# Kernel tuning notes

Hardware: AMD Instinct MI355X
Metric: run time of the kernel (lower is better)

Reference implementation:

```python
"""Hybrid bidirectional encoder layer (parallel head groups: chunked gMLP spatial gating + bidirectional RWKV-7 time mixing), memory cross-attention and a gated ConvFFN, applied with the same weights to two request groups.

Inputs:  x_prompt (BATCH, SEQ, D_MODEL), x_sample (DEC_BATCH, DEC_SEQ, D_MODEL),
         mem_prompt (BATCH, N_MEM, D_MODEL), mem_sample (DEC_BATCH, N_MEM, D_MODEL), weights (leading DEPTH axis).
Outputs: (y_prompt (BATCH, SEQ, D_MODEL), y_sample (DEC_BATCH, DEC_SEQ, D_MODEL)).
"""
import jax, jax.numpy as jnp
from jax import lax

D_MODEL = 4096
BATCH = 4
SEQ = 4096
DEPTH = 1
DEC_BATCH = 4
DEC_SEQ = 2048

MIX_A = D_MODEL // 2
MIX_B = D_MODEL - MIX_A
A_HEADS = 4
A_HEAD_DIM = MIX_A // A_HEADS
CHUNK = 128
B_HEAD_DIM = 64
B_HEADS = MIX_B // B_HEAD_DIM
LORA_W = 128
LORA_A = 128
LORA_G = 512
B_COLS = 3 * MIX_B + LORA_W + LORA_A + LORA_G
IN_COLS = 2 * MIX_A + B_COLS
N_MEM = 256
X_HEADS = 4
X_HEAD_DIM = D_MODEL // X_HEADS
D_FF = 11008
RMS_EPS = 1e-6
LN_EPS = 1e-5
GN_EPS = 64e-5
L2_EPS = 1e-12


def rms_norm(x, g):
    xf = x.astype(jnp.float32)
    y = xf * lax.rsqrt(jnp.mean(xf * xf, axis=-1, keepdims=True) + RMS_EPS)
    return (y * g.astype(jnp.float32)).astype(x.dtype)


def layer_norm(x, g, b, eps):
    xf = x.astype(jnp.float32)
    mu = jnp.mean(xf, axis=-1, keepdims=True)
    var = jnp.mean(jnp.square(xf - mu), axis=-1, keepdims=True)
    return ((xf - mu) * lax.rsqrt(var + eps) * g.astype(jnp.float32) + b.astype(jnp.float32)).astype(x.dtype)


def shift_prev(x):
    return jnp.pad(x, ((0, 0), (1, 0), (0, 0)))[:, :-1]


def shift_next(x):
    return jnp.pad(x, ((0, 0), (0, 1), (0, 0)))[:, 1:]


def chunk_spatial_gating(za, ln_g, ln_b, w_s, b_s):
    u, v = jnp.split(za, 2, axis=-1)
    v = layer_norm(v, ln_g, ln_b, LN_EPS)
    bsz, t, _ = v.shape
    v = v.reshape(bsz, t // CHUNK, CHUNK, A_HEADS, A_HEAD_DIM)
    mixed = jnp.einsum('hpq,bcqhd->bcphd', w_s, v) + b_s.T[None, None, :, :, None]
    return u * mixed.reshape(bsz, t, MIX_A)


def wkv_scan(r, w, k, v, a_neg, b, reverse):
    def step(S, inp):
        r_t, w_t, k_t, v_t, an_t, b_t = inp
        sa = jnp.einsum('bhij,bhj->bhi', S, an_t)
        S = S * w_t[:, :, None, :] + sa[..., None] * b_t[:, :, None, :] + v_t[..., None] * k_t[:, :, None, :]
        return S, jnp.einsum('bhij,bhj->bhi', S, r_t)
    bsz, _, h, n = r.shape
    s0 = jnp.zeros((bsz, h, n, n), jnp.float32)
    xs = tuple(jnp.moveaxis(z, 1, 0) for z in (r, w, k, v, a_neg, b))
    _, ys = lax.scan(step, s0, xs, reverse=reverse)
    return jnp.moveaxis(ys, 0, 1)


def rwkv7_bidir(zb, mu, w0, w_up_decay, a0, w_up_iclr, w_up_gate, k_k, k_a, r_k, gn_g, gn_b):
    zb = zb + mu * (0.5 * (shift_prev(zb) + shift_next(zb)) - zb)
    r, k, v, xw, xa, xg = jnp.split(
        zb, [MIX_B, 2 * MIX_B, 3 * MIX_B, 3 * MIX_B + LORA_W, 3 * MIX_B + LORA_W + LORA_A], axis=-1)
    bsz, t, _ = r.shape
    f32 = jnp.float32

    def heads(z):
        return z.reshape(bsz, t, B_HEADS, B_HEAD_DIM).astype(f32)

    g = jax.nn.sigmoid(xg) @ w_up_gate
    kk = heads(k * k_k)
    kk = kk * lax.rsqrt(jnp.maximum(jnp.sum(kk * kk, axis=-1, keepdims=True), L2_EPS))
    rh, vh = heads(r), heads(v)
    tw = jnp.tanh(xw)
    y = jnp.zeros_like(rh)
    bonus = jnp.zeros_like(rh)
    for d, rev in ((0, False), (1, True)):
        logw = -jax.nn.softplus(-(w0[d] + tw @ w_up_decay[d])) - 0.5
        decay = jnp.exp(-jnp.exp(logw.astype(f32)))
        a = jax.nn.sigmoid(a0[d] + xa @ w_up_iclr[d])
        k_d = k * (1.0 + (a - 1.0) * k_a)
        a_h, k_h = heads(a), heads(k_d)
        y = y + wkv_scan(rh, heads(decay), k_h, vh, -kk, kk * a_h, rev)
        bonus = bonus + jnp.sum(rh * k_h * r_k.astype(f32), axis=-1, keepdims=True) * vh
    mean = jnp.mean(y, axis=-1, keepdims=True)
    var = jnp.mean(jnp.square(y - mean), axis=-1, keepdims=True)
    yn = (y - mean) * lax.rsqrt(var + GN_EPS)
    yn = yn * gn_g.reshape(B_HEADS, B_HEAD_DIM).astype(f32) + gn_b.reshape(B_HEADS, B_HEAD_DIM).astype(f32)
    out = (yn + bonus).reshape(bsz, t, MIX_B).astype(zb.dtype)
    return out * g


def cross_attend(h, mem, w_q, w_kv, w_o):
    bsz, t, _ = h.shape
    q = (h @ w_q).reshape(bsz, t, X_HEADS, X_HEAD_DIM)
    k, v = jnp.split(mem @ w_kv, 2, axis=-1)
    k = k.reshape(bsz, N_MEM, X_HEADS, X_HEAD_DIM)
    v = v.reshape(bsz, N_MEM, X_HEADS, X_HEAD_DIM)
    s = jnp.einsum('bqhd,bkhd->bhqk', q, k).astype(jnp.float32) * (X_HEAD_DIM ** -0.5)
    p = jax.nn.softmax(s, axis=-1).astype(h.dtype)
    o = jnp.einsum('bhqk,bkhd->bqhd', p, v).reshape(bsz, t, D_MODEL)
    return o @ w_o


def conv_ffn(h, w_up, conv_w, conv_b, w_down):
    z = h @ w_up
    zp = jnp.pad(z, ((0, 0), (1, 1), (0, 0)))
    z = conv_w[0] * zp[:, :-2] + conv_w[1] * zp[:, 1:-1] + conv_w[2] * zp[:, 2:] + conv_b
    gate, val = jnp.split(z, 2, axis=-1)
    return (jax.nn.silu(gate) * val) @ w_down


def encoder_layer(x, mem, norm_mix, w_in, mu_shift, ln_v_g, ln_v_b, w_s, b_s, w0, w_up_decay, a0,
                  w_up_iclr, w_up_gate, k_k, k_a, r_k, gn_g, gn_b, w_out, norm_x, norm_mem, w_q, w_kv,
                  w_o, norm_ffn, w_ffn_up, conv_w, conv_b, w_ffn_down):
    z = rms_norm(x, norm_mix) @ w_in
    ya = chunk_spatial_gating(jax.nn.gelu(z[..., :2 * MIX_A]), ln_v_g, ln_v_b, w_s, b_s)
    yb = rwkv7_bidir(z[..., 2 * MIX_A:], mu_shift, w0, w_up_decay, a0, w_up_iclr, w_up_gate,
                     k_k, k_a, r_k, gn_g, gn_b)
    x = x + jnp.concatenate([ya, yb], axis=-1) @ w_out
    x = x + cross_attend(rms_norm(x, norm_x), rms_norm(mem, norm_mem), w_q, w_kv, w_o)
    x = x + conv_ffn(rms_norm(x, norm_ffn), w_ffn_up, conv_w, conv_b, w_ffn_down)
    return x


def trunk(x, mem, layer_params, norm_out):
    for l in range(DEPTH):
        x = encoder_layer(x, mem, *(p[l] for p in layer_params))
    return rms_norm(x, norm_out)


def setup_inputs(seed: int = 0) -> dict:
    key = jax.random.key(seed)
    ks = jax.random.split(key, 40)
    L, D = DEPTH, D_MODEL
    n = lambda i, shape: jax.random.normal(ks[i], shape, jnp.float32)
    u = lambda i, shape, lo, hi: jax.random.uniform(ks[i], shape, jnp.float32, lo, hi)
    return {
        "x_prompt": n(0, (BATCH, SEQ, D)),
        "x_sample": n(1, (DEC_BATCH, DEC_SEQ, D)),
        "mem_prompt": n(2, (BATCH, N_MEM, D)),
        "mem_sample": n(3, (DEC_BATCH, N_MEM, D)),
        "norm_mix": 1.0 + 0.02 * n(4, (L, D)),
        "w_in": n(5, (L, D, IN_COLS)) * D ** -0.5,
        "mu_shift": u(6, (L, B_COLS), 0.0, 1.0),
        "ln_v_g": 1.0 + 0.02 * n(7, (L, MIX_A)),
        "ln_v_b": 0.02 * n(8, (L, MIX_A)),
        "w_s": n(9, (L, A_HEADS, CHUNK, CHUNK)) * CHUNK ** -0.5,
        "b_s": 1.0 + 0.02 * n(10, (L, A_HEADS, CHUNK)),
        "w0": u(11, (L, 2, MIX_B), -6.0, 1.0),
        "w_up_decay": 0.1 * n(12, (L, 2, LORA_W, MIX_B)) * LORA_W ** -0.5,
        "a0": 0.1 * n(13, (L, 2, MIX_B)),
        "w_up_iclr": 0.1 * n(14, (L, 2, LORA_A, MIX_B)) * LORA_A ** -0.5,
        "w_up_gate": n(15, (L, LORA_G, MIX_B)) * LORA_G ** -0.5,
        "k_k": 0.85 + 0.02 * n(16, (L, MIX_B)),
        "k_a": 1.0 + 0.02 * n(17, (L, MIX_B)),
        "r_k": 0.1 * n(18, (L, B_HEADS, B_HEAD_DIM)),
        "gn_g": 1.0 + 0.02 * n(19, (L, MIX_B)),
        "gn_b": 0.02 * n(20, (L, MIX_B)),
        "w_out": n(21, (L, D, D)) * D ** -0.5,
        "norm_x": 1.0 + 0.02 * n(22, (L, D)),
        "norm_mem": 1.0 + 0.02 * n(23, (L, D)),
        "w_q": n(24, (L, D, D)) * D ** -0.5,
        "w_kv": n(25, (L, D, 2 * D)) * D ** -0.5,
        "w_o": n(26, (L, D, D)) * D ** -0.5,
        "norm_ffn": 1.0 + 0.02 * n(27, (L, D)),
        "w_ffn_up": n(28, (L, D, 2 * D_FF)) * D ** -0.5,
        "conv_w": n(29, (L, 3, 2 * D_FF)) * 3 ** -0.5,
        "conv_b": 0.02 * n(30, (L, 2 * D_FF)),
        "w_ffn_down": n(31, (L, D_FF, D)) * D_FF ** -0.5,
        "norm_out": 1.0 + 0.02 * n(32, (D,)),
    }


def reference(x_prompt, x_sample, mem_prompt, mem_sample, norm_mix, w_in, mu_shift, ln_v_g, ln_v_b,
              w_s, b_s, w0, w_up_decay, a0, w_up_iclr, w_up_gate, k_k, k_a, r_k, gn_g, gn_b, w_out,
              norm_x, norm_mem, w_q, w_kv, w_o, norm_ffn, w_ffn_up, conv_w, conv_b, w_ffn_down, norm_out):
    layer_params = (norm_mix, w_in, mu_shift, ln_v_g, ln_v_b, w_s, b_s, w0, w_up_decay, a0, w_up_iclr,
                    w_up_gate, k_k, k_a, r_k, gn_g, gn_b, w_out, norm_x, norm_mem, w_q, w_kv, w_o,
                    norm_ffn, w_ffn_up, conv_w, conv_b, w_ffn_down)
    y_prompt = trunk(x_prompt, mem_prompt, layer_params, norm_out)
    y_sample = trunk(x_sample, mem_sample, layer_params, norm_out)
    return (y_prompt, y_sample)
```

## Files before the change

kernel.hip:

```cpp
#include <hip/hip_runtime.h>
#include <cstdio>
#include <cstdint>

#ifndef I8_LO
#define I8_LO 16
#define I8_HI 40
#endif
#define GAS __attribute__((address_space(1)))
#define LAS __attribute__((address_space(3)))
typedef unsigned short bf16_t;
typedef short bf16x8 __attribute__((ext_vector_type(8)));
typedef float f32x4 __attribute__((ext_vector_type(4)));
typedef float f32x2 __attribute__((ext_vector_type(2)));
typedef unsigned u32x4 __attribute__((ext_vector_type(4)));
typedef unsigned u32x2 __attribute__((ext_vector_type(2)));
typedef int i32x4 __attribute__((ext_vector_type(4)));

constexpr int DM = 4096, MTOK = 24576, NTP = 16384;
constexpr int INC = 11008, DFF = 11008, NUP = 22016;
constexpr int ZB0 = 4096;
constexpr int NH = 32;
constexpr float RMS_EPS = 1e-6f, LN_EPS = 1e-5f, GN_EPS = 64e-5f, L2_EPS = 1e-12f;
constexpr int NPH = 16;
constexpr int UP_EARLY_ITEMS = (64 * (NUP / 32)) * 3 / 8;

constexpr size_t MiB = 1u << 20;
constexpr size_t WS_CTL = 0, CTL_ZERO_BYTES = 1 * MiB;
constexpr size_t WS_WIN = 2 * MiB;
constexpr size_t WS_WOUT = WS_WIN + 86 * MiB;
constexpr size_t WS_WQ = WS_WOUT + 32 * MiB;
constexpr size_t WS_WKV = WS_WQ + 32 * MiB;
constexpr size_t WS_WO = WS_WKV + 64 * MiB;
constexpr size_t WS_WGATE = WS_WO + 32 * MiB;
constexpr size_t WS_WLORA = WS_WGATE + 2 * MiB;
constexpr size_t WS_ALORA = WS_WLORA + 4 * MiB;
constexpr size_t WS_AGATE = WS_ALORA + 12 * MiB;
constexpr size_t WS_ZB = WS_ALORA;
constexpr size_t WS_MEMN = WS_AGATE + 24 * MiB;
constexpr size_t WS_KB = WS_MEMN + 16 * MiB;
constexpr size_t WS_VT = WS_KB + 16 * MiB;
constexpr size_t WS_SB = WS_VT + 16 * MiB;
constexpr size_t WS_H = WS_SB + 6 * MiB;
constexpr size_t WS_C = WS_H + 192 * MiB;
constexpr size_t WS_G = WS_C + 192 * MiB;
constexpr size_t WS_Z = WS_G + 96 * MiB;
constexpr size_t WS_END = WS_Z + 516 * MiB;
static_assert(WS_END <= (size_t)1400 * MiB, "workspace map");
constexpr int CW_BAR = 4096;
constexpr int CW_SS = 16384;
constexpr int CW_LN = CW_SS + 4 * MTOK;
constexpr int CW_ZS = CW_LN + 2 * MTOK;
constexpr int CW_WMAX = CW_ZS + MTOK;
constexpr int CW_RS0 = CW_WMAX + NUP;
constexpr int CW_WMIN = CW_RS0 + MTOK;
static_assert((CW_WMIN + 6144) * 4 <= (int)CTL_ZERO_BYTES, "ctl");

constexpr int RING_BYTES = 131072;
constexpr int XS_OFF = RING_BYTES;
constexpr int MISC_OFF = XS_OFF + 16384;
constexpr int LDS_BYTES = MISC_OFF + 256;
static_assert(LDS_BYTES <= 163840, "LDS");

#define RLX_AGENT __ATOMIC_RELAXED, __HIP_MEMORY_SCOPE_AGENT
#define LDS_WAIT() asm volatile("s_waitcnt lgkmcnt(0)" ::: "memory")
#define VM_WAIT() asm volatile("s_waitcnt vmcnt(0)" ::: "memory")
typedef __bf16 bf16x2v __attribute__((ext_vector_type(2)));
__device__ __forceinline__ unsigned cvt_pk_bf16(float lo, float hi) { return __builtin_bit_cast(unsigned, __builtin_convertvector((f32x2){lo, hi}, bf16x2v)); }
__device__ __forceinline__ float bflo(unsigned u) { return __builtin_bit_cast(float, u << 16); }
__device__ __forceinline__ float bfhi(unsigned u) { return __builtin_bit_cast(float, u & 0xffff0000u); }
__device__ __forceinline__ float bf2f(bf16_t b) { return __builtin_bit_cast(float, ((unsigned)b) << 16); }
__device__ __forceinline__ float fexp(float x) { return __builtin_amdgcn_exp2f(x * 1.4426950408889634f); }
__device__ __forceinline__ float frcp(float x) { return __builtin_amdgcn_rcpf(x); }
__device__ __forceinline__ float sigmoidf_(float x) { return frcp(1.0f + fexp(-x)); }
__device__ __forceinline__ float tanhf_(float x) { return 2.0f * sigmoidf_(2.0f * x) - 1.0f; }
__device__ __forceinline__ float gelu_tanh(float x) { const float u = 0.7978845608028654f * (x + 0.044715f * x * x * x); return x * sigmoidf_(2.0f * u); }
__device__ __forceinline__ f32x4 gelu_tanh4(const f32x4 x) {
    const float C1 = -2.0f * 0.7978845608028654f * 1.4426950408889634f, C2 = C1 * 0.044715f;
// ... 471 lines not shown
                    const int blk = ai * 2 + wr;
                    up[bj] = blk > 0 ? *(const LAS f32x4*)(xs + (((blk - 1)) * 2 + 1) * 256 + bj * HALF + lcol + 4 * n) : (f32x4){0.f, 0.f, 0.f, 0.f};
                    dn[bj] = blk < 3 ? *(const LAS f32x4*)(xs + (((blk + 1)) * 2 + 0) * 256 + bj * HALF + lcol + 4 * n) : (f32x4){0.f, 0.f, 0.f, 0.f};
                }
                f32x4 cz[4][2];
#pragma unroll
                for (int bj = 0; bj < 2; ++bj) {
                    const f32x4 V0 = acc[ai][bj][0][n], V1 = acc[ai][bj][1][n], V2 = acc[ai][bj][2][n], V3 = acc[ai][bj][3][n];
                    f32x4 PV, NX;
#pragma unroll
                    for (int j = 0; j < 4; ++j) { PV[j] = dpp_shr1_old(up[bj][j], V3[j]); NX[j] = dpp_shl1_old(dn[bj][j], V0[j]); }
                    cz[0][bj] = __builtin_elementwise_fma(c2[bj], V1, __builtin_elementwise_fma(c1[bj], V0, __builtin_elementwise_fma(c0[bj], PV, cbv[bj])));
                    cz[1][bj] = __builtin_elementwise_fma(c2[bj], V2, __builtin_elementwise_fma(c1[bj], V1, __builtin_elementwise_fma(c0[bj], V0, cbv[bj])));
                    cz[2][bj] = __builtin_elementwise_fma(c2[bj], V3, __builtin_elementwise_fma(c1[bj], V2, __builtin_elementwise_fma(c0[bj], V1, cbv[bj])));
                    cz[3][bj] = __builtin_elementwise_fma(c2[bj], NX, __builtin_elementwise_fma(c1[bj], V3, __builtin_elementwise_fma(c0[bj], V2, cbv[bj])));
                }
#pragma unroll
                for (int m = 0; m < 4; ++m) {
                    f32x4 sg;
#pragma unroll
                    for (int j = 0; j < 4; ++j) sg[j] = frcp(1.0f + __builtin_amdgcn_exp2f(cz[m][0][j]));
                    const f32x4 o = (cz[m][0] * cz[m][1]) * sg;
                    u32x2 w; w.x = cvt_pk_bf16(o[0], o[1]); w.y = cvt_pk_bf16(o[2], o[3]);
                    *(u32x2*)(Aout + (size_t)(rowb + ai * HALF + m) * DFF + hc0 + 4 * n) = w;
                }
            }
        }
    }
};
}


struct Args { const float* in[33]; float* out; unsigned char* ws; int ph_lo, ph_hi, rep, pad; };
struct Frame { LAS unsigned char* lds; int tid, lane, wave, G, bid; };
constexpr int NWAVES = 8;

template <int MAP> __device__ __forceinline__ void transpose_item(const float* W, int K, int N, bf16_t* WT, const float* g, LAS float* scr, int item, int lane) {
    const int nblk = N / 32, kb = item / nblk, nb = item % nblk, k0 = 64 * kb, n0 = 32 * nb;
    int r0 = n0; if (MAP == 1) { const int c = n0 < DFF ? n0 : n0 - DFF; r0 = 256 * (c >> 7) + (c & 127) + (n0 < DFF ? 0 : 128); }
#pragma unroll 8
    for (int i = 0; i < 32; ++i) { const int kk = 2 * i + (lane >> 5); float v = W[(size_t)(k0 + kk) * N + n0 + (lane & 31)]; if (g) v *= g[k0 + kk]; scr[kk * 33 + (lane & 31)] = v; }
    LDS_WAIT(); asm volatile("" ::: "memory");
    const int c = lane & 7;
#pragma unroll
    for (int j = 0; j < 4; ++j) { const int n = (lane >> 3) + 8 * j; const LAS float* s = scr + (8 * c) * 33 + n;
        u32x4 o; o.x = cvt_pk_bf16(s[0 * 33], s[1 * 33]); o.y = cvt_pk_bf16(s[2 * 33], s[3 * 33]); o.z = cvt_pk_bf16(s[4 * 33], s[5 * 33]); o.w = cvt_pk_bf16(s[6 * 33], s[7 * 33]);
        *(u32x4*)(WT + (size_t)(r0 + n) * K + k0 + 8 * c) = o; }
    LDS_WAIT(); asm volatile("" ::: "memory");
}
template <int MAP> __device__ __forceinline__ void convert_items(const float* W, const int K, const int N, bf16_t* WT, const float* g, LAS float* scr, int it, const int it_end, const int it_stride, const int lane, const int col0 = 0, const int ncols = 0) {
    const int nblk = (ncols ? ncols : N) / 32;
    float va[32];
#define CV_LOAD(IT, V) do { const int kb_ = (IT) / nblk, nb_ = (IT) % nblk; const float* p_ = W + (size_t)(64 * kb_ + (lane >> 5)) * N + col0 + 32 * nb_ + (lane & 31); \
        _Pragma("unroll") for (int i = 0; i < 32; ++i) V[i] = p_[(size_t)(2 * i) * N]; } while (0)
    if (it < it_end) CV_LOAD(it, va);
    while (it < it_end) {
        const int itn = it + it_stride;
        float vb[32];
        if (itn < it_end) CV_LOAD(itn, vb);
        const int kb = it / nblk, nb = it % nblk, k0 = 64 * kb, n0 = col0 + 32 * nb;
        int r0 = n0; if (MAP == 1) { const int c = n0 < DFF ? n0 : n0 - DFF; r0 = 256 * (c >> 7) + (c & 127) + (n0 < DFF ? 0 : 128); }
#pragma unroll
        for (int i = 0; i < 32; ++i) scr[(lane & 31) * 66 + 2 * i + (lane >> 5)] = va[i];
        LDS_WAIT(); asm volatile("" ::: "memory");
        const int c = lane & 7, nn = lane >> 3;
        f32x4 g0 = (f32x4){1.f, 1.f, 1.f, 1.f}, g1 = g0;
        if (g) { g0 = *(const f32x4*)(g + k0 + 8 * c); g1 = *(const f32x4*)(g + k0 + 8 * c + 4); }
#pragma unroll
        for (int j = 0; j < 4; ++j) { const int n = nn + 8 * j; const LAS f32x2* s = (const LAS f32x2*)(scr + n * 66 + 8 * c);
            const f32x2 a = s[0], b = s[1], d = s[2], e = s[3];
            u32x4 o; o.x = cvt_pk_bf16(a[0] * g0[0], a[1] * g0[1]); o.y = cvt_pk_bf16(b[0] * g0[2], b[1] * g0[3]); o.z = cvt_pk_bf16(d[0] * g1[0], d[1] * g1[1]); o.w = cvt_pk_bf16(e[0] * g1[2], e[1] * g1[3]);
            *(u32x4*)(WT + (size_t)(r0 + n) * K + k0 + 8 * c) = o; }
        LDS_WAIT(); asm volatile("" ::: "memory");
#pragma unroll
        for (int i = 0; i < 32; ++i) va[i] = vb[i];
        it = itn;
    }
#undef CV_LOAD
}
__device__ __forceinline__ unsigned pack4_i8(float a, float b, float c, float d) {
    const int ia = (int)__builtin_rintf(a), ib = (int)__builtin_rintf(b), ic = (int)__builtin_rintf(c), id = (int)__builtin_rintf(d);
    return ((unsigned)ia & 255u) | (((unsigned)ib & 255u) << 8) | (((unsigned)ic & 255u) << 16) | ((unsigned)id << 24);
}
__device__ __forceinline__ unsigned pack4_i8c(float a, float b, float c, float d) {
    int ia = (int)__builtin_rintf(a), ib = (int)__builtin_rintf(b), ic = (int)__builtin_rintf(c), id = (int)__builtin_rintf(d);
    ia = ia < -127 ? -127 : (ia > 127 ? 127 : ia); ib = ib < -127 ? -127 : (ib > 127 ? 127 : ib); ic = ic < -127 ? -127 : (ic > 127 ? 127 : ic); id = id < -127 ? -127 : (id > 127 ? 127 : id);
    return ((unsigned)ia & 255u) | (((unsigned)ib & 255u) << 8) | (((unsigned)ic & 255u) << 16) | ((unsigned)id << 24);
}
__device__ __forceinline__ void convert_items_i8(const float* W, const int K, const int N, signed char* WQ, const float* g, const float* wmax, LAS float* scr, int it, const int it_end, const int it_stride, const int lane) {
    const int nblk = N / 32;
    float va[32];
#define CV_LOAD(IT, V) do { const int kb_ = (IT) / nblk, nb_ = (IT) % nblk; const float* p_ = W + (size_t)(64 * kb_ + (lane >> 5)) * N + 32 * nb_ + (lane & 31); \
        _Pragma("unroll") for (int i = 0; i < 32; ++i) V[i] = p_[(size_t)(2 * i) * N]; } while (0)
    if (it < it_end) CV_LOAD(it, va);
    while (it < it_end) {
        const int itn = it + it_stride;
        float vb[32];
        if (itn < it_end) CV_LOAD(itn, vb);
        const int kb = it / nblk, nb = it % nblk, k0 = 64 * kb, n0 = 32 * nb;
        const int c_ = n0 < DFF ? n0 : n0 - DFF; const int r0 = 256 * (c_ >> 7) + (c_ & 127) + (n0 < DFF ? 0 : 128);
#pragma unroll
        for (int i = 0; i < 32; ++i) scr[(lane & 31) * 66 + 2 * i + (lane >> 5)] = va[i];
        LDS_WAIT(); asm volatile("" ::: "memory");
        const int c = lane & 7, nn = lane >> 3;
        const f32x4 g0 = *(const f32x4*)(g + k0 + 8 * c), g1 = *(const f32x4*)(g + k0 + 8 * c + 4);
#pragma unroll
        for (int j = 0; j < 4; ++j) { const int n = nn + 8 * j; const LAS f32x2* s = (const LAS f32x2*)(scr + n * 66 + 8 * c);
            const f32x2 a = s[0], b = s[1], d = s[2], e = s[3];
            const float iw = 127.0f * __builtin_amdgcn_rcpf(fmaxf(wmax[n0 + n], 1e-30f));
            u32x2 o; o.x = pack4_i8(a[0] * g0[0] * iw, a[1] * g0[1] * iw, b[0] * g0[2] * iw, b[1] * g0[3] * iw); o.y = pack4_i8(d[0] * g1[0] * iw, d[1] * g1[1] * iw, e[0] * g1[2] * iw, e[1] * g1[3] * iw);
            *(u32x2*)(WQ + (size_t)(r0 + n) * K + k0 + 8 * c) = o; }
        LDS_WAIT(); asm volatile("" ::: "memory");
#pragma unroll
        for (int i = 0; i < 32; ++i) va[i] = vb[i];
        it = itn;
    }
#undef CV_LOAD
}
__device__ __forceinline__ void rms_row_to_bf16(const float* xrow, const float* g, bf16_t* orow, int lane) {
    const f32x4* xr = (const f32x4*)xrow + 2 * lane;
    f32x4 v[8][2]; float s = 0.f;
#pragma unroll
    for (int j = 0; j < 8; ++j) { v[j][0] = xr[128 * j]; v[j][1] = xr[128 * j + 1];
        s += (v[j][0][0] * v[j][0][0] + v[j][0][1] * v[j][0][1]) + (v[j][0][2] * v[j][0][2] + v[j][0][3] * v[j][0][3]) + (v[j][1][0] * v[j][1][0] + v[j][1][1] * v[j][1][1]) + (v[j][1][2] * v[j][1][2] + v[j][1][3] * v[j][1][3]); }
    const float rs = __builtin_amdgcn_rsqf(wave_sum(s) * (1.f / DM) + RMS_EPS);
#pragma unroll
    for (int j = 0; j < 8; ++j) { const f32x4 g0 = ((const f32x4*)g)[2 * lane + 128 * j], g1 = ((const f32x4*)g)[2 * lane + 128 * j + 1];
        const f32x4 a = v[j][0] * rs * g0, b = v[j][1] * rs * g1;
        u32x4 w; w.x = cvt_pk_bf16(a[0], a[1]); w.y = cvt_pk_bf16(a[2], a[3]); w.z = cvt_pk_bf16(b[0], b[1]); w.w = cvt_pk_bf16(b[2], b[3]);
        ((u32x4*)orow)[lane + 64 * j] = w; }
}

__device__ __forceinline__ void rms_row_to_bf16_q8(const float* xrow, const float* g, bf16_t* orow, signed char* qrow, float* qscale, int lane) {
    const f32x4* xr = (const f32x4*)xrow + 2 * lane;
    f32x4 v[8][2]; float s = 0.f;
#pragma unroll
    for (int j = 0; j < 8; ++j) { v[j][0] = xr[128 * j]; v[j][1] = xr[128 * j + 1];
        s += (v[j][0][0] * v[j][0][0] + v[j][0][1] * v[j][0][1]) + (v[j][0][2] * v[j][0][2] + v[j][0][3] * v[j][0][3]) + (v[j][1][0] * v[j][1][0] + v[j][1][1] * v[j][1][1]) + (v[j][1][2] * v[j][1][2] + v[j][1][3] * v[j][1][3]); }
    const float rs = __builtin_amdgcn_rsqf(wave_sum(s) * (1.f / DM) + RMS_EPS);
    unsigned mxb = 0u;
#pragma unroll
    for (int j = 0; j < 8; ++j) { const f32x4 g0 = ((const f32x4*)g)[2 * lane + 128 * j], g1 = ((const f32x4*)g)[2 * lane + 128 * j + 1];
        v[j][0] = v[j][0] * rs * g0; v[j][1] = v[j][1] * rs * g1;
        u32x4 w; w.x = cvt_pk_bf16(v[j][0][0], v[j][0][1]); w.y = cvt_pk_bf16(v[j][0][2], v[j][0][3]); w.z = cvt_pk_bf16(v[j][1][0], v[j][1][1]); w.w = cvt_pk_bf16(v[j][1][2], v[j][1][3]);
        ((u32x4*)orow)[lane + 64 * j] = w;
        { const u32x4 ua = __builtin_bit_cast(u32x4, v[j][0]) & 0x7fffffffu, ub = __builtin_bit_cast(u32x4, v[j][1]) & 0x7fffffffu;
          const unsigned m0 = ua.x > ua.y ? ua.x : ua.y, m1 = ua.z > ua.w ? ua.z : ua.w, m2 = ub.x > ub.y ? ub.x : ub.y, m3 = ub.z > ub.w ? ub.z : ub.w;
          const unsigned m01 = m0 > m1 ? m0 : m1, m23 = m2 > m3 ? m2 : m3, m4 = m01 > m23 ? m01 : m23; mxb = m4 > mxb ? m4 : mxb; } }
#pragma unroll
    for (int o = 1; o < 64; o <<= 1) { const unsigned t = (unsigned)__shfl_xor((int)mxb, o); mxb = t > mxb ? t : mxb; }
    const float mx = fmaxf(__builtin_bit_cast(float, mxb), 1e-30f), iq = 127.0f * __builtin_amdgcn_rcpf(mx);
#pragma unroll
    for (int j = 0; j < 8; ++j) { u32x2 o; o.x = pack4_i8c(v[j][0][0] * iq, v[j][0][1] * iq, v[j][0][2] * iq, v[j][0][3] * iq); o.y = pack4_i8c(v[j][1][0] * iq, v[j][1][1] * iq, v[j][1][2] * iq, v[j][1][3] * iq);
        ((u32x2*)qrow)[lane + 64 * j] = o; }
    if (lane == 0) *qscale = mx * (1.0f / 127.0f);
}
__device__ __forceinline__ void convert_colblock_i8(const float* W, const int ldw, const int c0, signed char* WQ, float* wmax_out, LAS unsigned char* lds, const int wave, const int lane) {
    LAS unsigned* cm = (LAS unsigned*)(lds + 131072);
    { const float* p = W + (size_t)(512 * wave + (lane >> 5)) * ldw + c0 + (lane & 31); unsigned m = 0u;
#pragma unroll 16
      for (int i = 0; i < 256; ++i) { const unsigned a = __builtin_bit_cast(unsigned, p[(size_t)(2 * i) * ldw]) & 0x7fffffffu; m = a > m ? a : m; }
      const unsigned t = (unsigned)__shfl_xor((int)m, 32); m = t > m ? t : m;
      if (lane < 32) cm[wave * 32 + lane] = m; }
    LDS_WAIT(); __syncthreads();
    if (wave == 0 && lane < 32) { unsigned m = 0u;
#pragma unroll
        for (int w = 0; w < 8; ++w) { const unsigned t = cm[w * 32 + lane]; m = t > m ? t : m; }
        cm[256 + lane] = m; wmax_out[lane] = __builtin_bit_cast(float, m); }
    LDS_WAIT(); __syncthreads();
    LAS float* scr = (LAS float*)(lds + wave * 16384);
    for (int kb = wave; kb < 64; kb += 8) {
        const float* p_ = W + (size_t)(64 * kb + (lane >> 5)) * ldw + c0 + (lane & 31);
        float va[32];
#pragma unroll
        for (int i = 0; i < 32; ++i) va[i] = p_[(size_t)(2 * i) * ldw];
#pragma unroll
        for (int i = 0; i < 32; ++i) scr[(lane & 31) * 66 + 2 * i + (lane >> 5)] = va[i];
        LDS_WAIT(); asm volatile("" ::: "memory");
        const int c = lane & 7, nn = lane >> 3;
#pragma unroll
        for (int j = 0; j < 4; ++j) { const int n = nn + 8 * j; const LAS f32x2* s = (const LAS f32x2*)(scr + n * 66 + 8 * c);
            const f32x2 a = s[0], b = s[1], d = s[2], e = s[3];
            const float iw = 127.0f * __builtin_amdgcn_rcpf(fmaxf(__builtin_bit_cast(float, cm[256 + n]), 1e-30f));
            u32x2 o; o.x = pack4_i8c(a[0] * iw, a[1] * iw, b[0] * iw, b[1] * iw); o.y = pack4_i8c(d[0] * iw, d[1] * iw, e[0] * iw, e[1] * iw);
            *(u32x2*)(WQ + (size_t)n * 4096 + 64 * kb + 8 * c) = o; }
        LDS_WAIT(); asm volatile("" ::: "memory");
    }
    __syncthreads();
}
enum { I_XP = 0, I_XS, I_MP, I_MS, I_NMIX, I_WIN, I_MU, I_LNG, I_LNB, I_WS, I_BS, I_W0, I_WDEC, I_A0, I_WICLR, I_WGATE, I_KK, I_KA, I_RK, I_GNG, I_GNB, I_WOUT, I_NX, I_NMEM, I_WQ, I_WKV, I_WO, I_NFFN, I_WUP, I_CW, I_CB, I_WDOWN, I_NOUT };
// ... 34 lines not shown
    bf16_t* H0 = (bf16_t*)(ws + WS_H); bf16_t* YF = (bf16_t*)(ws + WS_H); bf16_t* X1B = (bf16_t*)(ws + WS_H);
    bf16_t* CAT = (bf16_t*)(ws + WS_C); signed char* WupQ = (signed char*)(ws + WS_C);
    signed char* X2Q = (signed char*)(ws + WS_G);
    float* zsc = (float*)(ctl + CW_ZS); float* wmaxf = (float*)(ctl + CW_WMAX);
    signed char* H0Q = (signed char*)(ws + WS_G);
    signed char* WinQ = (signed char*)(ws + WS_C);
    bf16_t* GB = (bf16_t*)(ws + WS_G); bf16_t* PB = (bf16_t*)(ws + WS_G);
    bf16_t* ZA = (bf16_t*)(ws + WS_Z); bf16_t* ZL = (bf16_t*)(ws + WS_Z + 192 * MiB); bf16_t* ZH = (bf16_t*)(ws + WS_Z + 228 * MiB); bf16_t* ACT = (bf16_t*)(ws + WS_Z);
    bf16_t* LORA = (bf16_t*)ARG_OUT;

    if (IN(0)) {
        LAS float* scr = (LAS float*)(F.lds + F.wave * 16384);
        constexpr int I_IN = 64 * (INC / 32), I_GT = 8 * (2048 / 32);
        for (int cb = (I8_LO - 16) * 8 + F.bid; cb < (I8_HI - 16) * 8; cb += F.G) convert_colblock_i8(ARGIN(I_WIN), INC, ZB0 + 32 * cb, WinQ + (size_t)(32 * cb) * DM, (float*)(ctl + CW_WMIN) + 32 * cb, F.lds, F.wave, F.lane);
        convert_items<0>(ARGIN(I_WIN), DM, INC, Wt_in, nullptr, scr, gw, 64 * (I8_LO * 256 / 32), NGW, F.lane, 0, I8_LO * 256);
        convert_items<0>(ARGIN(I_WIN), DM, INC, Wt_in, nullptr, scr, gw, 64 * ((INC - I8_HI * 256) / 32), NGW, F.lane, I8_HI * 256, INC - I8_HI * 256);
        convert_items<0>(ARGIN(I_WGATE), 512, 2048, Wt_gate, nullptr, scr, gw, I_GT, NGW, F.lane);
        for (int i = F.bid * 512 + F.tid; i < 8192 * 32; i += F.G * 512) {
            const int n = i & 8191, k8 = i >> 13, bq = n >> 11, c = n & 2047, k0 = 8 * k8;
            float f[8];
#pragma unroll
            for (int j = 0; j < 8; ++j) { const int k = k0 + j; float v = 0.f;
                if (bq < 2) { if (k < 128) v = ARGIN(I_WDEC)[((size_t)bq * 128 + k) * 2048 + c]; }
                else { if (k >= 128) v = ARGIN(I_WICLR)[((size_t)(bq - 2) * 128 + (k - 128)) * 2048 + c]; }
                f[j] = v; }
            *(u32x4*)(Wt_lora + (size_t)n * 256 + k0) = pack8(f);
        }
        for (int m = gw; m < MTOK; m += NGW) rms_row_to_bf16_q8(m < NTP ? ARGIN(I_XP) + (size_t)m * DM : ARGIN(I_XS) + (size_t)(m - NTP) * DM, ARGIN(I_NMIX), H0 + (size_t)m * DM, H0Q + (size_t)m * DM, (float*)(ctl + CW_RS0) + m, F.lane);
        for (int m = gw; m < 2048; m += NGW) rms_row_to_bf16(m < 1024 ? ARGIN(I_MP) + (size_t)m * DM : ARGIN(I_MS) + (size_t)(m - 1024) * DM, ARGIN(I_NMEM), memn + (size_t)m * DM, F.lane);
        SEAM(0);
    }
    if (IN(1)) {
        struct SchedZ { const char* A; const char* B; int lda, nT, lo, skip, brow0, G, c;
            __device__ __forceinline__ bool next(int i, pg8::Unit& u) const {
                const long L = (long)i * G + c; if (L >= (long)96 * nT) return false;
                int j; pg8::tile_order((int)L, 96, nT, u.pm, j); u.pn = j < lo ? j : j + skip; u.z = 0; u.pad = 0;
                u.A = A + (size_t)u.pm * 256 * lda * 2; u.B = B + (size_t)(u.pn - brow0) * 256 * lda * 2; return true; } };
        pg8::EpiBf16<1> E{ZA, DM, nullptr, nullptr, (const float*)(ctl + CW_RS0), (const float*)(ctl + CW_WMIN), (float*)(ctl + CW_LN), ZH, ZL};
        {
            SchedZ S8{(const char*)H0Q, (const char*)WinQ, DM / 2, I8_HI - I8_LO, 0, I8_LO, 16, F.G, F.bid};
            pg8::gemm_phase<pg8::EpiBf16<1>, SchedZ, true, true, true>(F.lds, DM / 2, DM / 2, DM / 2, S8, E); }
        SchedZ S{(const char*)H0, (const char*)Wt_in, DM, INC / 256 - (I8_HI - I8_LO), I8_LO, I8_HI - I8_LO, 0, F.G, F.bid};
        pg8::gemm_phase<pg8::EpiBf16<1>, SchedZ, true, true>(F.lds, DM, DM, DM, S, E);
        {
            const int nun = (MTOK / 256) * (INC / 256 - (I8_HI - I8_LO)), rounds = (nun + F.G - 1) / F.G, nbusy = nun - (rounds - 1) * F.G;
            const int nidle = F.G - nbusy;
            LAS float* scr = (LAS float*)(F.lds + F.wave * 16384);
            constexpr int I_SQ = 64 * (DM / 32), I_KV = 64 * (2 * DM / 32);
            const int w0 = (nidle > 0) ? ((F.bid - nbusy) * NWAVES + F.wave) : gw, nw = (nidle > 0) ? nidle * NWAVES : NGW;
            if (nidle == 0 || F.bid >= nbusy) {
                convert_items<0>(ARGIN(I_WOUT), DM, DM, Wt_out, nullptr, scr, w0, I_SQ, nw, F.lane);
                { const float* wq = ARGIN(I_WQ); const float* nx = ARGIN(I_NX);
                  const int t0_ = (nidle > 0) ? (F.bid - nbusy) * 512 + F.tid : F.bid * 512 + F.tid, tn_ = (nidle > 0) ? nidle * 512 : F.G * 512;
                  for (int i = t0_; i < DM * DM / 8; i += tn_) { const float g_ = nx[i >> 9]; const f32x4 a = ((const f32x4*)wq)[2 * i] * g_, b = ((const f32x4*)wq)[2 * i + 1] * g_;
                      u32x4 w; w.x = cvt_pk_bf16(a[0], a[1]); w.y = cvt_pk_bf16(a[2], a[3]); w.z = cvt_pk_bf16(b[0], b[1]); w.w = cvt_pk_bf16(b[2], b[3]); ((u32x4*)WQR)[i] = w; } }
                convert_items<0>(ARGIN(I_WKV), DM, 2 * DM, Wt_kv, nullptr, scr, w0, I_KV, nw, F.lane);
                convert_items<0>(ARGIN(I_WO), DM, DM, Wt_o, nullptr, scr, w0, I_SQ, nw, F.lane);
            }
        }
        SEAM(1);
    }
    if (IN(2)) {
        const float* mu = ARGIN(I_MU);
        {   constexpr int NIT = MTOK * 96; const int stride = F.G * 512;
            for (int base = F.bid * 512 + F.tid; base < NIT; base += 4 * stride) {
                u32x4 C[4], P[4], N[4]; f32x4 M0[4], M1[4];
#pragma unroll
                for (int k = 0; k < 4; ++k) { const int i_ = base + k * stride, i = i_ < NIT ? i_ : NIT - 1; const int row = i / 96, o = i - row * 96;
                    const int s0 = seq_start_of_row(row), T = seq_len_of_row(row), t = row - s0;
                    const bf16_t* zp = ZL + (size_t)row * 768 + 8 * o;
                    C[k] = *(const u32x4*)zp; P[k] = *(const u32x4*)(zp - (t > 0 ? 768 : 0)); N[k] = *(const u32x4*)(zp + (t < T - 1 ? 768 : 0));
                    M0[k] = *(const f32x4*)(mu + 6144 + 8 * o); M1[k] = *(const f32x4*)(mu + 6144 + 8 * o + 4); }
#pragma unroll
                for (int k = 0; k < 4; ++k) { const int i = base + k * stride; const int ic = i < NIT ? i : NIT - 1; const int row = ic / 96, o = ic - row * 96;
                    const int s0 = seq_start_of_row(row), T = seq_len_of_row(row), t = row - s0;
                    float c[8], p[8], n[8]; unpack8(C[k], c);
                    { u32x4 wp = P[k], wn = N[k]; if (!(t > 0)) wp = (u32x4){0u, 0u, 0u, 0u}; if (!(t < T - 1)) wn = (u32x4){0u, 0u, 0u, 0u}; unpack8(wp, p); unpack8(wn, n); }
                    float f[8];
#pragma unroll
                    for (int j = 0; j < 8; ++j) { const float m_ = j < 4 ? M0[k][j & 3] : M1[k][j & 3]; const float v = c[j] + m_ * (0.5f * (p[j] + n[j]) - c[j]);
                        f[j] = o < 16 ? tanhf_(v) : (o < 32 ? v : sigmoidf_(v)); }
                    if (i < NIT) { if (o < 32) *(u32x4*)(A_lora + (size_t)row * 256 + 8 * o) = pack8(f); else *(u32x4*)(A_gate + (size_t)row * 512 + 8 * (o - 32)) = pack8(f); }
                }
            }
        }
        {
            const float* wu = ARGIN(I_WUP); const float* nf = ARGIN(I_NFFN);
            if (F.G != 256)
            for (int it = gw; it < (NUP / 256) * 64; it += NGW) { const int nb = it % (NUP / 256), ks = it / (NUP / 256); unsigned m0 = 0u, m1 = 0u, m2 = 0u, m3 = 0u;
                const float* p = wu + (size_t)(ks * 64) * NUP + 256 * nb + 4 * F.lane;
#pragma unroll 16
                for (int k = 0; k < 64; ++k) { const f32x4 w4 = *(const f32x4*)(p + (size_t)k * NUP); const float g_ = nf[ks * 64 + k];
                    const unsigned b0 = __builtin_bit_cast(unsigned, w4[0] * g_) & 0x7fffffffu, b1 = __builtin_bit_cast(unsigned, w4[1] * g_) & 0x7fffffffu, b2 = __builtin_bit_cast(unsigned, w4[2] * g_) & 0x7fffffffu, b3 = __builtin_bit_cast(unsigned, w4[3] * g_) & 0x7fffffffu;
                    m0 = b0 > m0 ? b0 : m0; m1 = b1 > m1 ? b1 : m1; m2 = b2 > m2 ? b2 : m2; m3 = b3 > m3 ? b3 : m3; }
                unsigned* dst = (unsigned*)(ctl + CW_WMAX) + 256 * nb + 4 * F.lane;
                atomicMax(dst + 0, m0); atomicMax(dst + 1, m1); atomicMax(dst + 2, m2); atomicMax(dst + 3, m3); }
        }
        SEAM(2);
    }
    if (IN(3)) {
        pg8::SchedGrid S{(const char*)A_lora, (const char*)Wt_lora, 256, 256, MTOK / 256, 32, F.G, F.bid};
        pg8::EpiBf16<2> E{LORA, 8192, ARGIN(I_W0), ARGIN(I_A0), nullptr, nullptr, nullptr, nullptr, nullptr};
        pg8::gemm_phase<pg8::EpiBf16<2>, pg8::SchedGrid, true, true>(F.lds, 256, 256, 256, S, E);
        SEAM(3);
    }
    if (IN(4)) {
        constexpr int TC = 16, SM_LD = 136, TR_LD = 40;
// ... 267 lines not shown
        struct SchedKW { const char* KV; const char* WQ; int G, c;
            __device__ __forceinline__ bool next(int i, pg8::Unit& u) const {
                const long L = (long)i * G + c; if (L >= 512) return false;
                const int b = (int)L >> 6, r = (int)L & 63, h = r >> 4, pn = r & 15; u.pm = b * 4 + h; u.pn = pn; u.z = 0; u.pad = 0;
                u.A = KV + ((size_t)(b * 256) * (2 * DM) + h * 1024) * 2; u.B = WQ + ((size_t)(pn * 256) * DM + h * 1024) * 2; return true; } };
        SchedKW S{(const char*)KVB, (const char*)WQR, F.G, F.bid};
        pg8::EpiBf16<0> E{KWt, DM, nullptr, nullptr, nullptr, nullptr, nullptr};
        pg8::gemm_phase<pg8::EpiBf16<0>, SchedKW, true, true>(F.lds, 1024, 2 * DM, DM, S, E);
        {
            struct SchedVW { const char* WO; const char* KV; int G, c;
                __device__ __forceinline__ bool next(int i, pg8::Unit& u) const {
                    if (c < 0) return false;
                    const long L = (long)i * G + c; if (L >= 512) return false;
                    const int b = (int)L >> 6, r = (int)L & 63, pm = r >> 2, h = r & 3; u.pm = b * 16 + pm; u.pn = h; u.z = 0; u.pad = 0;
                    u.A = WO + ((size_t)(pm * 256) * DM + h * 1024) * 2; u.B = KV + ((size_t)(b * 256) * (2 * DM) + DM + h * 1024) * 2; return true; } };
            SchedVW S{(const char*)Wt_o, (const char*)KVB, F.G, F.bid};
            pg8::EpiBf16<0> E{VWt, 1024, nullptr, nullptr, nullptr, nullptr, nullptr};
            pg8::gemm_phase<pg8::EpiBf16<0>, SchedVW, true, true>(F.lds, 1024, DM, 2 * DM, S, E); }
        SEAM(8);
    }
    if (IN(9)) {
        {   struct SchedS { const char* X; const char* KW; int G, c;
                __device__ __forceinline__ bool next(int i, pg8::Unit& u) const {
                    const long L = (long)i * G + c; if (L >= 384) return false;
                    u.pm = (int)L >> 2; u.pn = (int)L & 3; const int b = seq_of_row(u.pm * 256); u.z = b; u.pad = 0;
                    u.A = X + (size_t)u.pm * 256 * DM * 2; u.B = KW + ((size_t)(b * 1024 + u.pn * 256) * DM) * 2; return true; } };
            SchedS S{(const char*)X1B, (const char*)KWt, F.G, F.bid};
            pg8::EpiSoftmax E{PB, xs, ss1};
            pg8::gemm_phase<pg8::EpiSoftmax, SchedS, true, true>(F.lds, DM, DM, DM, S, E); }
        {
            const int n2 = (384 > F.G && 384 <= 2 * F.G) ? 384 - F.G : 0;
            if (n2 && F.bid >= n2) { LAS float* scr = (LAS float*)(F.lds + F.wave * 16384);
                convert_items_i8(ARGIN(I_WUP), DM, NUP, WupQ, ARGIN(I_NFFN), wmaxf, scr, (F.bid - n2) * NWAVES + F.wave, UP_EARLY_ITEMS, (F.G - n2) * NWAVES, F.lane); } }
        SEAM(9);
    }
    if (IN(10)) { }
    if (IN(11)) {
        struct SchedA { const char* P; const char* VW; int G, c;
            __device__ __forceinline__ bool next(int i, pg8::Unit& u) const {
                const long L = (long)i * G + c; if (L >= 1536) return false;
                pg8::tile_order((int)L, 96, 16, u.pm, u.pn); const int b = seq_of_row(u.pm * 256); u.z = b; u.pad = 0;
                u.A = P + (size_t)u.pm * 256 * 1024 * 2; u.B = VW + ((size_t)(b * 4096 + u.pn * 256) * 1024) * 2; return true; } };
        SchedA S{(const char*)PB, (const char*)VWt, F.G, F.bid};
        pg8::EpiRes E{nullptr, nullptr, rep ? (bf16_t*)(ws + WS_Z + 256 * MiB) : X1B, rep ? ssd : ss2};
        pg8::gemm_phase<pg8::EpiRes, SchedA, true, true>(F.lds, 1024, 1024, 1024, S, E);
        if (!rep) {
            LAS float* scr = (LAS float*)(F.lds + F.wave * 16384);
            constexpr int I_UP = 64 * (NUP / 32);
            const int early = (384 > F.G && 384 <= 2 * F.G) ? UP_EARLY_ITEMS : 0;
            convert_items_i8(ARGIN(I_WUP), DM, NUP, WupQ, ARGIN(I_NFFN), wmaxf, scr, early + gw, I_UP, NGW, F.lane); }
        SEAM(11);
    }
    if (IN(12)) {
        for (int row = gw; row < MTOK; row += NGW) {
            const u32x4* xr = (const u32x4*)(X1B + (size_t)row * DM);
            const int prow = (row & ~63) + 16 * (row & 3) + ((row >> 2) & 15);
            float f[8][8]; float mx = 0.f;
#pragma unroll
            for (int j = 0; j < 8; ++j) { unpack8(xr[F.lane + 64 * j], f[j]);
#pragma unroll
                for (int e = 0; e < 8; ++e) mx = fmaxf(mx, fabsf(f[j][e])); }
#pragma unroll
            for (int o = 1; o < 64; o <<= 1) mx = fmaxf(mx, __shfl_xor(mx, o));
            mx = fmaxf(mx, 1e-30f);
            const float iq = 127.0f * __builtin_amdgcn_rcpf(mx);
#pragma unroll
            for (int j = 0; j < 8; ++j) { u32x2 o; o.x = pack4_i8(f[j][0] * iq, f[j][1] * iq, f[j][2] * iq, f[j][3] * iq); o.y = pack4_i8(f[j][4] * iq, f[j][5] * iq, f[j][6] * iq, f[j][7] * iq);
                ((u32x2*)(X2Q + (size_t)prow * DM))[F.lane + 64 * j] = o; }
            if (F.lane == 0) zsc[row] = __builtin_amdgcn_rsqf(ss2[row] * (1.0f / DM) + RMS_EPS) * (mx * (1.0f / 127.0f));
        }
        SEAM(12);
    }
    if (IN(13)) {
        pg8::SchedGrid S{(const char*)X2Q, (const char*)WupQ, DM / 2, DM / 2, MTOK / 256, NUP / 256, F.G, F.bid};
        pg8::EpiUp E{ACT, ZBf, zsc, wmaxf, ARGIN(I_CW), ARGIN(I_CB), xs};
        pg8::gemm_phase<pg8::EpiUp, pg8::SchedGrid, true, true, true>(F.lds, DM / 2, DM / 2, DM / 2, S, E);
        {
            const int nun = (MTOK / 256) * (NUP / 256), rounds = (nun + F.G - 1) / F.G, nbusy = nun - (rounds - 1) * F.G, nidle = F.G - nbusy;
            LAS float* scr = (LAS float*)(F.lds + F.wave * 16384);
            constexpr int I_DN = (DFF / 64) * (DM / 32);
            const int w0 = (nidle > 0) ? ((F.bid - nbusy) * NWAVES + F.wave) : gw, nw = (nidle > 0) ? nidle * NWAVES : NGW;
            if (nidle == 0 || F.bid >= nbusy) convert_items<0>(ARGIN(I_WDOWN), DFF, DM, Wt_down, nullptr, scr, w0, I_DN, nw, F.lane);
        }
        SEAM(13);
    }
    if (IN(14)) {
        const float* cw = ARGIN(I_CW); const float* cb = ARGIN(I_CB);
        for (int it = F.bid * 512 + F.tid; it < 96 * 2 * (DFF / 4); it += F.G * 512) {
            const int oq = it % (DFF / 4), pe = it / (DFF / 4), pm = pe >> 1, e = pe & 1;
            const int row = pm * 256 + (e ? 255 : 0), s0 = seq_start_of_row(row), T = seq_len_of_row(row), t = row - s0;
            const bool okp = e ? true : (t > 0), okn = e ? (t < T - 1) : true;
            const float* zc = ZBf + ((size_t)pm * 4 + (e ? 3 : 0)) * NUP;
            const float* zp = e ? ZBf + ((size_t)pm * 4 + 2) * NUP : (okp ? ZBf + ((size_t)(pm - 1) * 4 + 3) * NUP : zc);
            const float* zn = e ? (okn ? ZBf + ((size_t)(pm + 1) * 4 + 0) * NUP : zc) : ZBf + ((size_t)pm * 4 + 1) * NUP;
            f32x4 cz[2];
#pragma unroll
            for (int bj = 0; bj < 2; ++bj) { const int cc = bj * DFF + 4 * oq;
                f32x4 p_ = *(const f32x4*)(zp + cc), n_ = *(const f32x4*)(zn + cc); const f32x4 c_ = *(const f32x4*)(zc + cc);
                if (!okp) p_ = (f32x4){0.f, 0.f, 0.f, 0.f}; if (!okn) n_ = (f32x4){0.f, 0.f, 0.f, 0.f};
                cz[bj] = *(const f32x4*)(cw + cc) * p_ + *(const f32x4*)(cw + NUP + cc) * c_ + *(const f32x4*)(cw + 2 * NUP + cc) * n_ + *(const f32x4*)(cb + cc); }
            float o[4];
#pragma unroll
            for (int j = 0; j < 4; ++j) o[j] = cz[0][j] * sigmoidf_(cz[0][j]) * cz[1][j];
            *(u32x2*)(ACT + (size_t)row * DFF + 4 * oq) = (u32x2){cvt_pk_bf16(o[0], o[1]), cvt_pk_bf16(o[2], o[3])};
        }
        SEAM(14);
    }
    if (IN(15)) {
        pg8::SchedGrid S{(const char*)ACT, (const char*)Wt_down, DFF, DFF, MTOK / 256, DM / 256, F.G, F.bid};
        pg8::EpiRes E{nullptr, nullptr, rep ? (bf16_t*)(ws + WS_Z + 256 * MiB) : X1B, rep ? ssd : ss3};
        pg8::gemm_phase<pg8::EpiRes, pg8::SchedGrid, true, true>(F.lds, DFF, DFF, DFF, S, E);
        SEAM(15);
    }
    if (IN(16)) {
        const float* g = ARGIN(I_NOUT);
        for (int row = gw; row < MTOK; row += NGW) {
            const float rs = __builtin_amdgcn_rsqf(ss3[row] * (1.f / DM) + RMS_EPS);
            const u32x4* xr = (const u32x4*)(X1B + (size_t)row * DM); f32x4* yr = (f32x4*)(ARG_OUT + (size_t)row * DM);
#pragma unroll 4
            for (int j = 0; j < 8; ++j) { float f[8]; unpack8(xr[F.lane + 64 * j], f); const f32x4 g0 = ((const f32x4*)g)[2 * (F.lane + 64 * j)], g1 = ((const f32x4*)g)[2 * (F.lane + 64 * j) + 1];
                yr[2 * (F.lane + 64 * j)] = (f32x4){f[0], f[1], f[2], f[3]} * rs * g0; yr[2 * (F.lane + 64 * j) + 1] = (f32x4){f[4], f[5], f[6], f[7]} * rs * g1; }
        }
    }
#undef IN
#undef SEAM
}

#ifndef MK_SINGLE
#define MK_SINGLE 1
#endif
extern "C" void kernel_launch(void* const* d_in, const int* in_sizes, int n_in, void* d_out, int out_size, void* d_ws, size_t ws_size, hipStream_t stream) {
    static int grid = 0;
    if (grid == 0) {
        if (n_in != 33 || out_size != MTOK * DM || ws_size < WS_END) { fprintf(stderr, "kernel_launch: unexpected shapes (n_in %d out %d ws %zu, need %zu)\n", n_in, out_size, ws_size, (size_t)WS_END); grid = -1; return; }
        int dev = 0, cus = 0, per_cu = 0;
        if (hipGetDevice(&dev) != hipSuccess || hipDeviceGetAttribute(&cus, hipDeviceAttributeMultiprocessorCount, dev) != hipSuccess) { grid = -1; return; }
        if (hipFuncSetAttribute((const void*)fwd, hipFuncAttributeMaxDynamicSharedMemorySize, LDS_BYTES) != hipSuccess) { fprintf(stderr, "kernel_launch: hipFuncSetAttribute failed\n"); grid = -1; return; }
        if (hipOccupancyMaxActiveBlocksPerMultiprocessor(&per_cu, (const void*)fwd, NWAVES * 64, LDS_BYTES) != hipSuccess || per_cu < 1) fprintf(stderr, "kernel_launch: occupancy query says %d\n", per_cu);
        (void)hipGetLastError();
        grid = cus;
    }
    if (grid < 0) return;
    (void)hipMemsetAsync((char*)d_ws + WS_CTL, 0, CTL_ZERO_BYTES, stream);
    Args a{};
    for (int i = 0; i < 33; ++i) a.in[i] = (const float*)d_in[i];
    a.out = (float*)d_out; a.ws = (unsigned char*)d_ws;
#if MK_SINGLE
    a.ph_lo = 0; a.ph_hi = NPH + 1;
    hipLaunchKernelGGL(fwd, dim3(grid), dim3(NWAVES * 64), LDS_BYTES, stream, a);
#else
    for (int p = 0; p <= NPH; ++p) { a.ph_lo = p; a.ph_hi = p + 1; a.rep = 0; hipLaunchKernelGGL(fwd, dim3(grid), dim3(NWAVES * 64), LDS_BYTES, stream, a);
#ifdef PROBE_MASK2
        if (((PROBE_MASK2) >> p) & 1) { a.rep = 1; hipLaunchKernelGGL(fwd, dim3(grid), dim3(NWAVES * 64), LDS_BYTES, stream, a); }
#endif
    }
#endif
}
```

Before: 8.385 ms.

## Prefetch next rows in norm phases, use nontemporal weight loads, enlarge early up-convert

```diff
diff --git a/kernel.hip b/kernel.hip
--- a/kernel.hip
+++ b/kernel.hip
@@ -22,7 +22,7 @@
 constexpr int NH = 32;
 constexpr float RMS_EPS = 1e-6f, LN_EPS = 1e-5f, GN_EPS = 64e-5f, L2_EPS = 1e-12f;
 constexpr int NPH = 16;
-constexpr int UP_EARLY_ITEMS = (64 * (NUP / 32)) * 3 / 8;
+constexpr int UP_EARLY_ITEMS = (64 * (NUP / 32)) * 6 / 8;
 
 constexpr size_t MiB = 1u << 20;
 constexpr size_t WS_CTL = 0, CTL_ZERO_BYTES = 1 * MiB;
@@ -600,7 +600,7 @@
     const int nblk = (ncols ? ncols : N) / 32;
     float va[32];
 #define CV_LOAD(IT, V) do { const int kb_ = (IT) / nblk, nb_ = (IT) % nblk; const float* p_ = W + (size_t)(64 * kb_ + (lane >> 5)) * N + col0 + 32 * nb_ + (lane & 31); \
-        _Pragma("unroll") for (int i = 0; i < 32; ++i) V[i] = p_[(size_t)(2 * i) * N]; } while (0)
+        _Pragma("unroll") for (int i = 0; i < 32; ++i) V[i] = __builtin_nontemporal_load(p_ + (size_t)(2 * i) * N); } while (0)
     if (it < it_end) CV_LOAD(it, va);
     while (it < it_end) {
         const int itn = it + it_stride;
@@ -639,7 +639,7 @@
     const int nblk = N / 32;
     float va[32];
 #define CV_LOAD(IT, V) do { const int kb_ = (IT) / nblk, nb_ = (IT) % nblk; const float* p_ = W + (size_t)(64 * kb_ + (lane >> 5)) * N + 32 * nb_ + (lane & 31); \
-        _Pragma("unroll") for (int i = 0; i < 32; ++i) V[i] = p_[(size_t)(2 * i) * N]; } while (0)
+        _Pragma("unroll") for (int i = 0; i < 32; ++i) V[i] = __builtin_nontemporal_load(p_ + (size_t)(2 * i) * N); } while (0)
     if (it < it_end) CV_LOAD(it, va);
     while (it < it_end) {
         const int itn = it + it_stride;
@@ -669,7 +669,7 @@
     const f32x4* xr = (const f32x4*)xrow + 2 * lane;
     f32x4 v[8][2]; float s = 0.f;
 #pragma unroll
-    for (int j = 0; j < 8; ++j) { v[j][0] = xr[128 * j]; v[j][1] = xr[128 * j + 1];
+    for (int j = 0; j < 8; ++j) { v[j][0] = __builtin_nontemporal_load(xr + 128 * j); v[j][1] = __builtin_nontemporal_load(xr + 128 * j + 1);
         s += (v[j][0][0] * v[j][0][0] + v[j][0][1] * v[j][0][1]) + (v[j][0][2] * v[j][0][2] + v[j][0][3] * v[j][0][3]) + (v[j][1][0] * v[j][1][0] + v[j][1][1] * v[j][1][1]) + (v[j][1][2] * v[j][1][2] + v[j][1][3] * v[j][1][3]); }
     const float rs = __builtin_amdgcn_rsqf(wave_sum(s) * (1.f / DM) + RMS_EPS);
 #pragma unroll
@@ -683,7 +683,7 @@
     const f32x4* xr = (const f32x4*)xrow + 2 * lane;
     f32x4 v[8][2]; float s = 0.f;
 #pragma unroll
-    for (int j = 0; j < 8; ++j) { v[j][0] = xr[128 * j]; v[j][1] = xr[128 * j + 1];
+    for (int j = 0; j < 8; ++j) { v[j][0] = __builtin_nontemporal_load(xr + 128 * j); v[j][1] = __builtin_nontemporal_load(xr + 128 * j + 1);
         s += (v[j][0][0] * v[j][0][0] + v[j][0][1] * v[j][0][1]) + (v[j][0][2] * v[j][0][2] + v[j][0][3] * v[j][0][3]) + (v[j][1][0] * v[j][1][0] + v[j][1][1] * v[j][1][1]) + (v[j][1][2] * v[j][1][2] + v[j][1][3] * v[j][1][3]); }
     const float rs = __builtin_amdgcn_rsqf(wave_sum(s) * (1.f / DM) + RMS_EPS);
     unsigned mxb = 0u;
@@ -824,7 +824,7 @@
                 convert_items<0>(ARGIN(I_WOUT), DM, DM, Wt_out, nullptr, scr, w0, I_SQ, nw, F.lane);
                 { const float* wq = ARGIN(I_WQ); const float* nx = ARGIN(I_NX);
                   const int t0_ = (nidle > 0) ? (F.bid - nbusy) * 512 + F.tid : F.bid * 512 + F.tid, tn_ = (nidle > 0) ? nidle * 512 : F.G * 512;
-                  for (int i = t0_; i < DM * DM / 8; i += tn_) { const float g_ = nx[i >> 9]; const f32x4 a = ((const f32x4*)wq)[2 * i] * g_, b = ((const f32x4*)wq)[2 * i + 1] * g_;
+                  for (int i = t0_; i < DM * DM / 8; i += tn_) { const float g_ = nx[i >> 9]; const f32x4 a = __builtin_nontemporal_load((const f32x4*)wq + 2 * i) * g_, b = __builtin_nontemporal_load((const f32x4*)wq + 2 * i + 1) * g_;
                       u32x4 w; w.x = cvt_pk_bf16(a[0], a[1]); w.y = cvt_pk_bf16(a[2], a[3]); w.z = cvt_pk_bf16(b[0], b[1]); w.w = cvt_pk_bf16(b[2], b[3]); ((u32x4*)WQR)[i] = w; } }
                 convert_items<0>(ARGIN(I_WKV), DM, 2 * DM, Wt_kv, nullptr, scr, w0, I_KV, nw, F.lane);
                 convert_items<0>(ARGIN(I_WO), DM, DM, Wt_o, nullptr, scr, w0, I_SQ, nw, F.lane);
@@ -1198,12 +1198,21 @@
         SEAM(11);
     }
     if (IN(12)) {
+        u32x4 cur[8]; float s2c = 0.f;
+        if (gw < MTOK) { const u32x4* x0 = (const u32x4*)(X1B + (size_t)gw * DM);
+#pragma unroll
+            for (int j = 0; j < 8; ++j) cur[j] = x0[F.lane + 64 * j];
+            s2c = ss2[gw]; }
         for (int row = gw; row < MTOK; row += NGW) {
-            const u32x4* xr = (const u32x4*)(X1B + (size_t)row * DM);
+            const int nrow = row + NGW < MTOK ? row + NGW : row;
+            const u32x4* xn = (const u32x4*)(X1B + (size_t)nrow * DM); u32x4 nxt[8];
+#pragma unroll
+            for (int j = 0; j < 8; ++j) nxt[j] = xn[F.lane + 64 * j];
+            const float s2n = ss2[nrow], ss2r = s2c;
             const int prow = (row & ~63) + 16 * (row & 3) + ((row >> 2) & 15);
             float f[8][8]; float mx = 0.f;
 #pragma unroll
-            for (int j = 0; j < 8; ++j) { unpack8(xr[F.lane + 64 * j], f[j]);
+            for (int j = 0; j < 8; ++j) { unpack8(cur[j], f[j]);
 #pragma unroll
                 for (int e = 0; e < 8; ++e) mx = fmaxf(mx, fabsf(f[j][e])); }
 #pragma unroll
@@ -1213,7 +1222,10 @@
 #pragma unroll
             for (int j = 0; j < 8; ++j) { u32x2 o; o.x = pack4_i8(f[j][0] * iq, f[j][1] * iq, f[j][2] * iq, f[j][3] * iq); o.y = pack4_i8(f[j][4] * iq, f[j][5] * iq, f[j][6] * iq, f[j][7] * iq);
                 ((u32x2*)(X2Q + (size_t)prow * DM))[F.lane + 64 * j] = o; }
-            if (F.lane == 0) zsc[row] = __builtin_amdgcn_rsqf(ss2[row] * (1.0f / DM) + RMS_EPS) * (mx * (1.0f / 127.0f));
+            if (F.lane == 0) zsc[row] = __builtin_amdgcn_rsqf(ss2r * (1.0f / DM) + RMS_EPS) * (mx * (1.0f / 127.0f));
+#pragma unroll
+            for (int j = 0; j < 8; ++j) cur[j] = nxt[j];
+            s2c = s2n;
         }
         SEAM(12);
     }
@@ -1260,12 +1272,28 @@
     }
     if (IN(16)) {
         const float* g = ARGIN(I_NOUT);
+        f32x4 G0[8], G1[8];
+#pragma unroll
+        for (int j = 0; j < 8; ++j) { G0[j] = ((const f32x4*)g)[2 * (F.lane + 64 * j)]; G1[j] = ((const f32x4*)g)[2 * (F.lane + 64 * j) + 1]; }
+        u32x4 cur[8]; float ssc = 0.f;
+        if (gw < MTOK) { const u32x4* x0 = (const u32x4*)(X1B + (size_t)gw * DM);
+#pragma unroll
+            for (int j = 0; j < 8; ++j) cur[j] = x0[F.lane + 64 * j];
+            ssc = ss3[gw]; }
         for (int row = gw; row < MTOK; row += NGW) {
-            const float rs = __builtin_amdgcn_rsqf(ss3[row] * (1.f / DM) + RMS_EPS);
-            const u32x4* xr = (const u32x4*)(X1B + (size_t)row * DM); f32x4* yr = (f32x4*)(ARG_OUT + (size_t)row * DM);
-#pragma unroll 4
-            for (int j = 0; j < 8; ++j) { float f[8]; unpack8(xr[F.lane + 64 * j], f); const f32x4 g0 = ((const f32x4*)g)[2 * (F.lane + 64 * j)], g1 = ((const f32x4*)g)[2 * (F.lane + 64 * j) + 1];
-                yr[2 * (F.lane + 64 * j)] = (f32x4){f[0], f[1], f[2], f[3]} * rs * g0; yr[2 * (F.lane + 64 * j) + 1] = (f32x4){f[4], f[5], f[6], f[7]} * rs * g1; }
+            const int nrow = row + NGW < MTOK ? row + NGW : row;
+            const u32x4* xn = (const u32x4*)(X1B + (size_t)nrow * DM); u32x4 nxt[8];
+#pragma unroll
+            for (int j = 0; j < 8; ++j) nxt[j] = xn[F.lane + 64 * j];
+            const float ssn = ss3[nrow];
+            const float rs = __builtin_amdgcn_rsqf(ssc * (1.f / DM) + RMS_EPS);
+            f32x4* yr = (f32x4*)(ARG_OUT + (size_t)row * DM);
+#pragma unroll
+            for (int j = 0; j < 8; ++j) { float f[8]; unpack8(cur[j], f);
+                yr[2 * (F.lane + 64 * j)] = (f32x4){f[0], f[1], f[2], f[3]} * rs * G0[j]; yr[2 * (F.lane + 64 * j) + 1] = (f32x4){f[4], f[5], f[6], f[7]} * rs * G1[j]; }
+#pragma unroll
+            for (int j = 0; j < 8; ++j) cur[j] = nxt[j];
+            ssc = ssn;
         }
     }
 #undef IN
```

Result: no change. 8.258 ms (-1.5%).
